# Performance work log

Measured on AMD Instinct MI355X. Metric: run time of the kernel, lower is better.

Reference implementation:

```python
"""Hybrid bidirectional encoder trunk (DEPTH layers), applied to two request batches with shared weights.

Even layers: one combined input projection feeding two parallel mixers -- differential attention
(8 heads, T5 relative-position bias) and FNet-style 2-D Fourier mixing (4 channel groups) --
concatenated into one output projection. Odd layers: short gated convolution mixer.
Every layer is followed by a gated ConvFFN. Sandwich RMSNorm around every sub-layer.

Inputs:  x_prompt (BATCH, SEQ, D_MODEL), x_sample (DEC_BATCH, DEC_SEQ, D_MODEL), weights.
Outputs: (y_prompt (BATCH, SEQ, D_MODEL), y_sample (DEC_BATCH, DEC_SEQ, D_MODEL)).
"""
import math
import jax, jax.numpy as jnp
from jax import lax

D_MODEL = 2048
BATCH = 2
SEQ = 4096
DEPTH = 4
DEC_BATCH = 8
DEC_SEQ = 2048

HEAD_DIM = 64
V_DIM = 2 * HEAD_DIM
ATTN_WIDTH = D_MODEL // 2
N_HEADS = ATTN_WIDTH // V_DIM
FOURIER_WIDTH = D_MODEL - ATTN_WIDTH
N_FGROUPS = 4
FGROUP_DIM = FOURIER_WIDTH // N_FGROUPS
AB_IN_WIDTH = 3 * ATTN_WIDTH + FOURIER_WIDTH
CONV_DIM = D_MODEL
CONV_K = 3
D_FF = (11 * D_MODEL) // 4
NUM_BUCKETS = 32
MAX_DISTANCE = 128
Q_BLOCK = 128
N_AB_LAYERS = (DEPTH + 1) // 2
N_C_LAYERS = DEPTH // 2
EPS = 1e-6


def rms_norm(x, g):
    xf = x.astype(jnp.float32)
    xf = xf * lax.rsqrt(jnp.mean(xf * xf, axis=-1, keepdims=True) + EPS)
    return (xf * g.astype(jnp.float32)).astype(x.dtype)


def dwconv3(x, w):
    """Centred depthwise conv over positions. x: (B, S, C), w: (3, C); zero padding."""
    xp = jnp.pad(x, ((0, 0), (1, 1), (0, 0)))
    return xp[:, :-2] * w[0] + xp[:, 1:-1] * w[1] + xp[:, 2:] * w[2]


def rel_bucket(rel):
    """T5 bidirectional relative-position bucket. rel = key_pos - query_pos (int32)."""
    nb = NUM_BUCKETS // 2
    ret = jnp.where(rel > 0, nb, 0)
    n = jnp.abs(rel)
    max_exact = nb // 2
    nf = jnp.maximum(n, 1).astype(jnp.float32)
    large = max_exact + (jnp.log(nf / max_exact) / math.log(MAX_DISTANCE / max_exact)
                         * (nb - max_exact)).astype(jnp.int32)
    large = jnp.minimum(large, nb - 1)
    return ret + jnp.where(n < max_exact, n, large)


def lambda_init_fn(layer_idx):
    return 0.8 - 0.6 * math.exp(-0.3 * layer_idx)


def diff_attention(q, k, v, rel_bias, lam):
    """q, k: (B, S, H, 2, d); v: (B, S, H, 2d); rel_bias: (NUM_BUCKETS, H); lam: scalar.
    Sweeps 128-query blocks; returns (B, S, H, 2d)."""
    B, S = q.shape[0], q.shape[1]
    nblk = S // Q_BLOCK
    qb = q.reshape(B, nblk, Q_BLOCK, N_HEADS, 2, HEAD_DIM).transpose(1, 0, 2, 3, 4, 5)
    starts = jnp.arange(nblk, dtype=jnp.int32) * Q_BLOCK
    kpos = jnp.arange(S, dtype=jnp.int32)
    scale = HEAD_DIM ** -0.5

    def one_block(args):
        qblk, start = args
        qpos = start + jnp.arange(Q_BLOCK, dtype=jnp.int32)
        bucket = rel_bucket(kpos[None, :] - qpos[:, None])
        bias = jnp.transpose(rel_bias[bucket], (2, 0, 1)).astype(jnp.float32)
        s = jnp.einsum('bqhmd,bkhmd->bhmqk', qblk, k).astype(jnp.float32) * scale
        s = s + bias[None, :, None]
        p = jax.nn.softmax(s, axis=-1)
        a = p[:, :, 0] - lam * p[:, :, 1]
        return jnp.einsum('bhqk,bkhe->bqhe', a.astype(v.dtype), v)

    o = lax.map(one_block, (qb, starts))
    return o.transpose(1, 0, 2, 3, 4).reshape(B, S, N_HEADS, V_DIM)


def mixer_ab(h, w_in, w_out, lq1, lk1, lq2, lk2, subln_g, rel_bias, lambda_init):
    """Parallel differential attention + Fourier mixing. h: (B, S, D)."""
    B, S, _ = h.shape
    z = h @ w_in
    q = z[..., :ATTN_WIDTH].reshape(B, S, N_HEADS, 2, HEAD_DIM)
    k = z[..., ATTN_WIDTH:2 * ATTN_WIDTH].reshape(B, S, N_HEADS, 2, HEAD_DIM)
    v = z[..., 2 * ATTN_WIDTH:3 * ATTN_WIDTH].reshape(B, S, N_HEADS, V_DIM)
    f = z[..., 3 * ATTN_WIDTH:]
    lam = (jnp.exp(jnp.sum(lq1.astype(jnp.float32) * lk1.astype(jnp.float32)))
           - jnp.exp(jnp.sum(lq2.astype(jnp.float32) * lk2.astype(jnp.float32)))
           + lambda_init)
    o = diff_attention(q, k, v, rel_bias, lam)
    o = (rms_norm(o, subln_g) * (1.0 - lambda_init)).reshape(B, S, ATTN_WIDTH)
    fg = f.reshape(B, S, N_FGROUPS, FGROUP_DIM).astype(jnp.float32)
    fo = jnp.real(jnp.fft.fft2(fg, axes=(1, 3), norm='ortho'))
    fo = fo.astype(h.dtype).reshape(B, S, FOURIER_WIDTH)
    return jnp.concatenate([o, fo], axis=-1) @ w_out


def mixer_c(h, w_in, conv_w, w_out):
    """Short gated conv: y = W_out(B * conv3(C * x~)), with [B, C, x~] = W_in h."""
    z = h @ w_in
    bg, cg, xv = jnp.split(z, 3, axis=-1)
    return (bg * dwconv3(cg * xv, conv_w)) @ w_out


def conv_ffn(h, w_gate, w_up, conv_w, conv_b, w_down):
    """Gated MLP with centred depthwise conv between up-projection and activation."""
    g = dwconv3(h @ w_gate, conv_w) + conv_b
    return (jax.nn.silu(g) * (h @ w_up)) @ w_down


def run_trunk(x, rel_bias, norm_pre_mix, norm_post_mix, norm_pre_ffn, norm_post_ffn,
              ab_w_in, ab_w_out, ab_lambda_q1, ab_lambda_k1, ab_lambda_q2, ab_lambda_k2, ab_subln,
              c_w_in, c_conv, c_w_out, ffn_w_gate, ffn_w_up, ffn_conv, ffn_conv_b, ffn_w_down):
    for i in range(DEPTH):
        j = i // 2
        h = rms_norm(x, norm_pre_mix[i])
        if i % 2 == 0:
            m = mixer_ab(h, ab_w_in[j], ab_w_out[j], ab_lambda_q1[j], ab_lambda_k1[j],
                         ab_lambda_q2[j], ab_lambda_k2[j], ab_subln[j], rel_bias,
                         lambda_init_fn(i))
        else:
            m = mixer_c(h, c_w_in[j], c_conv[j], c_w_out[j])
        x = x + rms_norm(m, norm_post_mix[i])
        h = rms_norm(x, norm_pre_ffn[i])
        f = conv_ffn(h, ffn_w_gate[i], ffn_w_up[i], ffn_conv[i], ffn_conv_b[i], ffn_w_down[i])
        x = x + rms_norm(f, norm_post_ffn[i])
    return x


def setup_inputs(seed: int = 0) -> dict:
    key = jax.random.key(seed)
    ks = jax.random.split(key, 24)
    f32 = jnp.float32

    def nrm(k, shape, scale):
        return jax.random.normal(k, shape, f32) * scale

    def gain(k, shape):
        return 1.0 + 0.05 * jax.random.normal(k, shape, f32)

    return {
        "x_prompt": nrm(ks[0], (BATCH, SEQ, D_MODEL), 1.0),
        "x_sample": nrm(ks[1], (DEC_BATCH, DEC_SEQ, D_MODEL), 1.0),
        "rel_bias": nrm(ks[2], (NUM_BUCKETS, N_HEADS), 0.5),
        "norm_pre_mix": gain(ks[3], (DEPTH, D_MODEL)),
        "norm_post_mix": gain(ks[4], (DEPTH, D_MODEL)),
        "norm_pre_ffn": gain(ks[5], (DEPTH, D_MODEL)),
        "norm_post_ffn": gain(ks[6], (DEPTH, D_MODEL)),
        "ab_w_in": nrm(ks[7], (N_AB_LAYERS, D_MODEL, AB_IN_WIDTH), D_MODEL ** -0.5),
        "ab_w_out": nrm(ks[8], (N_AB_LAYERS, D_MODEL, D_MODEL), D_MODEL ** -0.5),
        "ab_lambda_q1": nrm(ks[9], (N_AB_LAYERS, HEAD_DIM), 0.1),
        "ab_lambda_k1": nrm(ks[10], (N_AB_LAYERS, HEAD_DIM), 0.1),
        "ab_lambda_q2": nrm(ks[11], (N_AB_LAYERS, HEAD_DIM), 0.1),
        "ab_lambda_k2": nrm(ks[12], (N_AB_LAYERS, HEAD_DIM), 0.1),
        "ab_subln": gain(ks[13], (N_AB_LAYERS, V_DIM)),
        "c_w_in": nrm(ks[14], (N_C_LAYERS, D_MODEL, 3 * CONV_DIM), D_MODEL ** -0.5),
        "c_conv": nrm(ks[15], (N_C_LAYERS, CONV_K, CONV_DIM), CONV_K ** -0.5),
        "c_w_out": nrm(ks[16], (N_C_LAYERS, CONV_DIM, D_MODEL), CONV_DIM ** -0.5),
        "ffn_w_gate": nrm(ks[17], (DEPTH, D_MODEL, D_FF), D_MODEL ** -0.5),
        "ffn_w_up": nrm(ks[18], (DEPTH, D_MODEL, D_FF), D_MODEL ** -0.5),
        "ffn_conv": nrm(ks[19], (DEPTH, CONV_K, D_FF), CONV_K ** -0.5),
        "ffn_conv_b": nrm(ks[20], (DEPTH, D_FF), 0.02),
        "ffn_w_down": nrm(ks[21], (DEPTH, D_FF, D_MODEL), D_FF ** -0.5),
    }


def reference(x_prompt, x_sample, rel_bias, norm_pre_mix, norm_post_mix, norm_pre_ffn, norm_post_ffn,
              ab_w_in, ab_w_out, ab_lambda_q1, ab_lambda_k1, ab_lambda_q2, ab_lambda_k2, ab_subln,
              c_w_in, c_conv, c_w_out, ffn_w_gate, ffn_w_up, ffn_conv, ffn_conv_b, ffn_w_down):
    y_prompt = run_trunk(x_prompt, rel_bias, norm_pre_mix, norm_post_mix, norm_pre_ffn, norm_post_ffn,
                         ab_w_in, ab_w_out, ab_lambda_q1, ab_lambda_k1, ab_lambda_q2, ab_lambda_k2,
                         ab_subln, c_w_in, c_conv, c_w_out, ffn_w_gate, ffn_w_up, ffn_conv,
                         ffn_conv_b, ffn_w_down)
    y_sample = run_trunk(x_sample, rel_bias, norm_pre_mix, norm_post_mix, norm_pre_ffn, norm_post_ffn,
                         ab_w_in, ab_w_out, ab_lambda_q1, ab_lambda_k1, ab_lambda_q2, ab_lambda_k2,
                         ab_subln, c_w_in, c_conv, c_w_out, ffn_w_gate, ffn_w_up, ffn_conv,
                         ffn_conv_b, ffn_w_down)
    return (y_prompt, y_sample)
```

## Files before the change

### kernel.hip

```cpp
#include <hip/hip_runtime.h>
#include <hip/hip_cooperative_groups.h>
#include <cstdio>
#include <cstdint>
namespace cg = cooperative_groups;

#ifndef MK_ONE_LAUNCH
#define MK_ONE_LAUNCH 1
#endif

#define LAS __attribute__((address_space(3)))
typedef unsigned short bf16_t;
typedef short bf16x8 __attribute__((ext_vector_type(8)));
typedef float f32x4 __attribute__((ext_vector_type(4)));
typedef float f32x16 __attribute__((ext_vector_type(16)));
typedef unsigned u32x4 __attribute__((ext_vector_type(4)));
typedef unsigned u32x2 __attribute__((ext_vector_type(2)));
typedef float f32x2_t __attribute__((ext_vector_type(2)));
typedef __bf16 bf16x2_t __attribute__((ext_vector_type(2)));

constexpr int DM = 2048, NTOK = 24576, NTOK_P = 8192, SEQ_P = 4096, SEQ_S = 2048, DFF = 5632, NLAYER = 4;
constexpr float EPS = 1e-6f;
constexpr float LOG2E = 1.4426950408889634f;
constexpr float QSCALE = 0.125f * LOG2E;

// ... 185 lines not shown
        for (int ai = 0; ai < 2; ++ai)
#pragma unroll
            for (int m = 0; m < 4; ++m) { bf16_t* rowp = p0 + (size_t)(ai * HALF + m * 16) * ldc;
                float rsc = 1.f; if (rsm == 1) rsc = rss_rstd(rs[ai * HALF + wr * 64 + m * 16 + fr]);
#pragma unroll
                for (int bj = 0; bj < 2; ++bj) { const f32x4 v0 = acc[ai][bj][m][0] * cs[bj][0] * rsc, v1 = acc[ai][bj][m][1] * cs[bj][1] * rsc;
                    u32x4 w; w.x = cvtpk(v0[0], v0[1]); w.y = cvtpk(v0[2], v0[3]); w.z = cvtpk(v1[0], v1[1]); w.w = cvtpk(v1[2], v1[3]);
                    *(u32x4*)(rowp + bj * HALF) = w; } }
    }
};
struct AddrPlain { bf16_t* out; int ldc; const rss_t* rss;
    __device__ __forceinline__ void get(const Unit& u, bf16_t*& base, int& l, float& sc, const rss_t*& rs, int& rsm) const { base = out + (size_t)u.pm * 256 * ldc + u.pn * 256; l = ldc; sc = 1.f;
        rs = rss + u.pm * 256; rsm = rss ? 1 : 0; } };
struct AddrAB1 { bf16_t* zqkf; bf16_t* vt; const rss_t* rss;
    __device__ __forceinline__ void get(const Unit& u, bf16_t*& base, int& l, float& sc, const rss_t*& rs, int& rsm) const {
        if (u.z == 0) { base = zqkf + (size_t)u.pm * 256 * 3072 + u.pn * 256; l = 3072; sc = (u.pn < 4) ? QSCALE : 1.f; rs = rss + u.pm * 256; rsm = 1; }
        else { base = vt + (size_t)u.pm * 256 * NTOK + u.pn * 256; l = NTOK; sc = 1.f; rs = rss + u.pn * 256; rsm = 2; } } };
struct AddrF1 { bf16_t* yt;
    __device__ __forceinline__ void get(const Unit& u, bf16_t*& base, int& l, float& sc, const rss_t*& rs, int& rsm) const {
        sc = 1.f; rs = nullptr; rsm = 0; const int g = u.z;
        if (u.pn < 32) { const int b = u.pn >> 4, s0 = (u.pn & 15) * 256; base = yt + ((size_t)(g * 256) * 2 + b) * 8192 + (size_t)u.pm * 4096 + s0; l = 2 * 8192; }
        else { const int t = u.pn * 256 - NTOK_P, b = t >> 11, s0 = t & 2047; base = yt + YT_S_OFF / 2 + ((size_t)(g * 256) * 8 + b) * 4096 + (size_t)u.pm * 2048 + s0; l = 8 * 4096; } } };
struct AddrF2 { bf16_t* cat; int tok0, S;
    __device__ __forceinline__ void get(const Unit& u, bf16_t*& base, int& l, float& sc, const rss_t*& rs, int& rsm) const {
        rs = nullptr; rsm = 0; const int b = u.z >> 2, g = u.z & 3; base = cat + (size_t)(tok0 + b * S + u.pm * 256) * DM + 1024 + g * 256; l = DM; sc = 1.f; } };

struct ProbF1G {
    const char* Hh; const char* Wg; const char* Wu; int K, lda, ldb, G, c;
    __device__ __forceinline__ bool next(int i, Unit& u) const {
        const int L = i * G + c; if (L >= 2304) return false;
        if (L < 2112) { tile_map(L, 96, 22, u.pm, u.pn); u.z = 0; } else { tile_map(L - 2112, 96, 2, u.pm, u.pn); u.z = 1; }
        return true; }
    __device__ __forceinline__ const char* a_ptr(const Unit& u) const { return Hh + (size_t)u.pm * 256 * 2048 * 2; }
    __device__ __forceinline__ const char* b_ptr(const Unit& u) const { return (u.z ? Wu + (size_t)20 * 256 * 2048 * 2 : Wg) + (size_t)u.pn * 256 * 2048 * 2; }
};
struct AddrF1G { bf16_t* gate; bf16_t* upraw; const rss_t* rss;
    __device__ __forceinline__ void get(const Unit& u, bf16_t*& base, int& l, float& sc, const rss_t*& rs, int& rsm) const { sc = 1.f; rs = rss + u.pm * 256;
        if (u.z == 0) { base = gate + (size_t)u.pm * 256 * DFF + u.pn * 256; l = DFF; rsm = 1; } else { base = upraw + (size_t)u.pm * 256 * 512 + u.pn * 256; l = 512; rsm = 0; } } };
struct EpiMulHalves {
    bf16_t* out; int ldc; const rss_t* rss;
    __device__ __forceinline__ void operator()(const f32x4 (&acc)[2][2][4][2], const Unit& u, int wr, int wc, int fr, int fq) const {
        bf16_t* p0 = out + (size_t)(u.pm * 256 + wr * 64 + fr) * ldc + u.pn * 128 + wc * 32 + 8 * fq;
#pragma unroll
        for (int ai = 0; ai < 2; ++ai)
#pragma unroll
            for (int m = 0; m < 4; ++m) { const float r2 = 1.f / ((float)rss[u.pm * 256 + ai * HALF + wr * 64 + m * 16 + fr] * RSS_INV + 1e-6f);
                const f32x4 v0 = acc[ai][0][m][0] * acc[ai][1][m][0] * r2, v1 = acc[ai][0][m][1] * acc[ai][1][m][1] * r2;
                u32x4 w; w.x = cvtpk(v0[0], v0[1]); w.y = cvtpk(v0[2], v0[3]); w.z = cvtpk(v1[0], v1[1]); w.w = cvtpk(v1[2], v1[3]);
                *(u32x4*)(p0 + (size_t)(ai * HALF + m * 16) * ldc) = w; }
    }
};
template <bool SILU> struct EpiConvMul {
    const bf16_t* src; bf16_t* out; const float* cw; const float* cb; int ld;
    unsigned* wcnt; unsigned wtarget; unsigned* tmo; LAS unsigned char* l2;
    __device__ __forceinline__ void operator()(const f32x4 (&acc)[2][2][4][2], const Unit& u, int wr, int wc, int fr, int fq) const {
        if (wcnt) { volatile LAS unsigned* fl = (volatile LAS unsigned*)(l2 + 5120);
            if (*fl == 0u) {
                if (threadIdx.x == 0) { unsigned sp = 0;
                    while (__hip_atomic_load(wcnt, __ATOMIC_RELAXED, __HIP_MEMORY_SCOPE_AGENT) < wtarget) { __builtin_amdgcn_s_sleep(1);
                        if ((++sp & 255u) == 0u) { if (__hip_atomic_load(tmo, __ATOMIC_RELAXED, __HIP_MEMORY_SCOPE_AGENT)) break; if (sp > (1u << 22)) { atomicAdd(tmo, 1u); break; } } }
                    __builtin_amdgcn_fence(__ATOMIC_ACQUIRE, "agent"); }
                asm volatile("s_waitcnt vmcnt(0) lgkmcnt(0)" ::: "memory"); __builtin_amdgcn_s_barrier();
                if (threadIdx.x == 0) *fl = 1u;
                asm volatile("s_waitcnt lgkmcnt(0)" ::: "memory"); __builtin_amdgcn_s_barrier(); asm volatile("" ::: "memory"); } }
        const int lane = threadIdx.x & 63; const int laneR = (lane & 48) | ((lane - 1) & 15), laneL = (lane & 48) | ((lane + 1) & 15);
#pragma unroll
        for (int bj = 0; bj < 2; ++bj) {
            const int c0 = u.pn * 256 + bj * HALF + wc * 32 + 8 * fq;
            float w0[8], w1[8], w2[8], bb[8];
#pragma unroll
            for (int h = 0; h < 2; ++h) { const f32x4 a = *(const f32x4*)(cw + c0 + 4 * h), b = *(const f32x4*)(cw + ld + c0 + 4 * h), c = *(const f32x4*)(cw + 2 * ld + c0 + 4 * h);
                f32x4 d = (f32x4){0.f, 0.f, 0.f, 0.f}; if (SILU) d = *(const f32x4*)(cb + c0 + 4 * h);
#pragma unroll
                for (int e = 0; e < 4; ++e) { w0[4 * h + e] = a[e]; w1[4 * h + e] = b[e]; w2[4 * h + e] = c[e]; bb[4 * h + e] = d[e]; } }
#pragma unroll
            for (int ai = 0; ai < 2; ++ai) {
                u32x4 cur[4], et, eb;
                {
                    const int row0 = u.pm * 256 + ai * HALF + wr * 64;
                    const int smask = row0 < NTOK_P ? (SEQ_P - 1) : (SEQ_S - 1);
                    const bool hp = (row0 & smask) != 0, hn = ((row0 + 63) & smask) != smask;
                    const bf16_t* sp = src + (size_t)(row0 + fr) * ld + c0;
#pragma unroll
                    for (int m = 0; m < 4; ++m) cur[m] = *(const u32x4*)(sp + (size_t)(m * 16) * ld);
                    const bf16_t* s0 = src + (size_t)row0 * ld + c0;
                    et = *(const u32x4*)(hp ? s0 - ld : s0); eb = *(const u32x4*)(hn ? s0 + (size_t)64 * ld : s0);
                    if (!hp) et = (u32x4){0u, 0u, 0u, 0u}; if (!hn) eb = (u32x4){0u, 0u, 0u, 0u};
                }
                asm volatile("" ::: "memory");
                u32x4 Rp = et;
#pragma unroll
                for (int m = 0; m < 4; ++m) {
                    const int row = u.pm * 256 + ai * HALF + wr * 64 + m * 16 + fr;
                    const u32x4 cu = cur[m];
                    u32x4 R, L, Ln;
#pragma unroll
                    for (int e = 0; e < 4; ++e) { R[e] = (unsigned)__shfl((int)cu[e], laneR); L[e] = (unsigned)__shfl((int)cu[e], laneL); }
                    if (m < 3) {
#pragma unroll
                        for (int e = 0; e < 4; ++e) Ln[e] = (unsigned)__shfl((int)cur[m < 3 ? m + 1 : 3][e], laneL);
                    } else Ln = eb;
                    u32x4 pv, nx;
#pragma unroll
                    for (int e = 0; e < 4; ++e) { pv[e] = fr == 0 ? Rp[e] : R[e]; nx[e] = fr == 15 ? Ln[e] : L[e]; }
                    Rp = R;
                    float r[8];
#pragma unroll
                    for (int e = 0; e < 4; ++e) {
                        float g0 = w0[2 * e] * bflo(pv[e]) + w1[2 * e] * bflo(cu[e]) + w2[2 * e] * bflo(nx[e]) + bb[2 * e];
                        float g1 = w0[2 * e + 1] * bfhi(pv[e]) + w1[2 * e + 1] * bfhi(cu[e]) + w2[2 * e + 1] * bfhi(nx[e]) + bb[2 * e + 1];
                        if (SILU) { g0 = g0 * __builtin_amdgcn_rcpf(1.f + __builtin_amdgcn_exp2f(-g0 * LOG2E)); g1 = g1 * __builtin_amdgcn_rcpf(1.f + __builtin_amdgcn_exp2f(-g1 * LOG2E)); }
                        r[2 * e] = g0 * acc[ai][bj][m][e >> 1][(2 * e) & 3]; r[2 * e + 1] = g1 * acc[ai][bj][m][e >> 1][(2 * e + 1) & 3]; }
                    u32x4 w; w.x = cvtpk(r[0], r[1]); w.y = cvtpk(r[2], r[3]); w.z = cvtpk(r[4], r[5]); w.w = cvtpk(r[6], r[7]);
                    *(u32x4*)(out + (size_t)row * ld + c0) = w; }
                asm volatile("" ::: "memory");
            }
            asm volatile("" ::: "memory");
// ... 85 lines not shown
    const int lane = tid & 63, w = __builtin_amdgcn_readfirstlane(tid >> 6), g = w & 3, mp = w >> 2, r32 = lane & 31, hi = lane >> 5;
    LAS float* bt = (LAS float*)(lds + LDS_BT);
    if (tid < 257) bt[tid] = biasT[h * 260 + tid];
    const float cL = biasT[h * 260], cR = biasT[h * 260 + 256];
    bf16x8 qr[4];
    { const bf16_t* qp = zqkf + (size_t)(tokbase + q0 + 32 * g + r32) * 3072 + h * 128 + mp * 64 + 8 * hi;
#pragma unroll
      for (int d0 = 0; d0 < 4; ++d0) qr[d0] = *(const bf16x8*)(qp + 16 * d0); }
    const int NT = S >> 6;
    unsigned voff[5];
#pragma unroll
    for (int k = 0; k < 5; ++k) { const int q = w + 8 * k; const int sp = q < 9 ? q : (q < 18 ? q - 9 : q - 18); const int ci = sp * 64 + lane; const int row = ci / 9; int ch = ci - row * 9; ch = ch > 7 ? 7 : ch;
        voff[k] = q < 18 ? (unsigned)(row * 3072 + ch * 8) * 2u : (q < 36 ? (unsigned)(row * NTOK + ch * 8) * 2u : 0u); }
    const char* kg0 = (const char*)(zqkf + (size_t)tokbase * 3072 + 1024 + h * 128);
    const char* vg0 = (const char*)(Vt + (size_t)(h * 128) * NTOK + tokbase);
#define AT_DMA(t, stg) do { const char* kb0_ = kg0 + (size_t)(t) * (64 * 3072 * 2); const char* vb0_ = vg0 + (size_t)(t) * 128; \
        _Pragma("unroll") for (int k = 0; k < 5; ++k) { const int q = w + 8 * k; const char* b_ = q < 9 ? kb0_ : (q < 18 ? kb0_ + 128 : (q < 36 ? vb0_ : kb0_)); \
            const int d_ = q < 36 ? (stg) * AT_STAGE + q * 1024 : 3 * AT_STAGE + (q - 36) * 1024; \
            __builtin_amdgcn_global_load_lds((const unsigned*)(b_ + voff[k]), (LAS unsigned*)(lds + d_), 16, 0, 0); } } while (0)
    AT_DMA(0, 0); if (1 < NT) AT_DMA(1, 1);
    asm volatile("s_waitcnt vmcnt(0)" ::: "memory");
    __syncthreads();
    float m_run = -INFINITY, l_run = 0.f;
    f32x16 o[4];
#pragma unroll
    for (int d = 0; d < 4; ++d)
#pragma unroll
        for (int r = 0; r < 16; ++r) o[d][r] = 0.f;
    const int kap = 16 * ((r32 >> 2) & 1) + (r32 & 3) + 4 * (r32 >> 3);
    const int qw0 = q0 + 32 * g, qpos = qw0 + r32;
    f32x16 p1; bf16x8 pw0, pw1;
    f32x16 negm; float cfold = 1e30f;
    m_run = 0.f;
#pragma unroll
    for (int r = 0; r < 16; ++r) negm[r] = 0.f;
#pragma unroll
    for (int r = 0; r < 16; ++r) p1[r] = 0.f;
    pw0 = (bf16x8){0, 0, 0, 0, 0, 0, 0, 0}; pw1 = pw0;
#define AT_BARV5() asm volatile("s_waitcnt vmcnt(5) lgkmcnt(0)\n\ts_barrier" ::: "memory")
#define AT_BARV0() asm volatile("s_waitcnt vmcnt(0) lgkmcnt(0)\n\ts_barrier" ::: "memory")
#define AT_BAR() asm volatile("s_waitcnt lgkmcnt(0)\n\ts_barrier" ::: "memory")
#define AT_X(t, STAGE_OP) do { \
        LAS const unsigned char* st_ = lds + so; LAS const unsigned char* kb_ = st_ + mp * AT_K1 + kap * AT_PITCH + hi * 16; \
        bf16x8 ka_[4], kc_[4]; \
        ka_[0] = *(const LAS bf16x8*)(kb_); ka_[1] = *(const LAS bf16x8*)(kb_ + 32 * AT_PITCH); ka_[2] = *(const LAS bf16x8*)(kb_ + 32); ka_[3] = *(const LAS bf16x8*)(kb_ + 32 * AT_PITCH + 32); \
        __builtin_amdgcn_sched_barrier(0); \
        STAGE_OP; \
        kc_[0] = *(const LAS bf16x8*)(kb_ + 64); kc_[1] = *(const LAS bf16x8*)(kb_ + 32 * AT_PITCH + 64); kc_[2] = *(const LAS bf16x8*)(kb_ + 96); kc_[3] = *(const LAS bf16x8*)(kb_ + 32 * AT_PITCH + 96); \
        __builtin_amdgcn_sched_barrier(0); \
        const int k0_ = (t) * 64; const bool farl_ = k0_ + 63 - qw0 <= -128, farr_ = k0_ - (qw0 + 31) >= 128; \
        const float c_ = farl_ ? cL : (farr_ ? cR : 0.f); \
        if (c_ != cfold) { cfold = c_; _Pragma("unroll") for (int r = 0; r < 16; ++r) negm[r] = c_ - m_run; } \
        f32x16 p0_; \
        p0_ = __builtin_amdgcn_mfma_f32_32x32x16_bf16(ka_[0], qr[0], negm, 0, 0, 0); p1 = __builtin_amdgcn_mfma_f32_32x32x16_bf16(ka_[1], qr[0], negm, 0, 0, 0); \
        p0_ = __builtin_amdgcn_mfma_f32_32x32x16_bf16(ka_[2], qr[1], p0_, 0, 0, 0); p1 = __builtin_amdgcn_mfma_f32_32x32x16_bf16(ka_[3], qr[1], p1, 0, 0, 0); \
        p0_ = __builtin_amdgcn_mfma_f32_32x32x16_bf16(kc_[0], qr[2], p0_, 0, 0, 0); p1 = __builtin_amdgcn_mfma_f32_32x32x16_bf16(kc_[1], qr[2], p1, 0, 0, 0); \
        p0_ = __builtin_amdgcn_mfma_f32_32x32x16_bf16(kc_[2], qr[3], p0_, 0, 0, 0); p1 = __builtin_amdgcn_mfma_f32_32x32x16_bf16(kc_[3], qr[3], p1, 0, 0, 0); \
        if (!farl_ && !farr_) { const int rb_ = k0_ + 16 * hi - qpos + 128; \
            _Pragma("unroll") for (int r = 0; r < 16; ++r) { const int i0 = min(max(rb_ + r, 0), 256), i1 = min(max(rb_ + 32 + r, 0), 256); \
                p0_[r] += bt[i0]; p1[r] += bt[i1]; } } \
        float tm_ = fmaxf(p0_[0], p1[0]); \
        _Pragma("unroll") for (int r = 1; r < 16; ++r) tm_ = fmaxf(tm_, fmaxf(p0_[r], p1[r])); \
        { auto rr_ = __builtin_amdgcn_permlane32_swap(__float_as_uint(tm_), __float_as_uint(tm_), false, false);     \
          tm_ = fmaxf(__uint_as_float(rr_[0]), __uint_as_float(rr_[1])); }                   \
          \
          \
        if ((t) == 0 || __any(tm_ > 8.f)) { const float dl_ = (t) == 0 ? tm_ : fmaxf(tm_, 0.f); const float al_ = (t) == 0 ? 0.f : __builtin_amdgcn_exp2f(-dl_); m_run += dl_; l_run *= al_; \
            _Pragma("unroll") for (int r = 0; r < 16; ++r) { p0_[r] -= dl_; p1[r] -= dl_; negm[r] = c_ - m_run; } \
            _Pragma("unroll") for (int d = 0; d < 4; ++d) _Pragma("unroll") for (int r = 0; r < 16; ++r) o[d][r] *= al_; } \
        float ls_ = 0.f; \
        _Pragma("unroll") for (int r = 0; r < 16; ++r) { p0_[r] = __builtin_amdgcn_exp2f(p0_[r]); ls_ += p0_[r]; } \
        l_run += ls_; \
        u32x4 a_, b_; \
        a_.x = cvtpk(p0_[0], p0_[1]); a_.y = cvtpk(p0_[2], p0_[3]); a_.z = cvtpk(p0_[4], p0_[5]); a_.w = cvtpk(p0_[6], p0_[7]); \
        b_.x = cvtpk(p0_[8], p0_[9]); b_.y = cvtpk(p0_[10], p0_[11]); b_.z = cvtpk(p0_[12], p0_[13]); b_.w = cvtpk(p0_[14], p0_[15]); \
        pw0 = __builtin_bit_cast(bf16x8, a_); pw1 = __builtin_bit_cast(bf16x8, b_); } while (0)
#define AT_VRD(dst, db) do { LAS const unsigned char* vd_ = vb_ + (db) * 32 * AT_PITCH; dst[0] = *(const LAS bf16x8*)(vd_); dst[1] = *(const LAS bf16x8*)(vd_ + 16); \
        dst[2] = *(const LAS bf16x8*)(vd_ + 64); dst[3] = *(const LAS bf16x8*)(vd_ + 80); __builtin_amdgcn_sched_barrier(0); } while (0)
#define AT_PV(f, db) do { o[db] = __builtin_amdgcn_mfma_f32_32x32x16_bf16(f[0], pw0, o[db], 0, 0, 0); o[db] = __builtin_amdgcn_mfma_f32_32x32x16_bf16(f[1], pw1, o[db], 0, 0, 0); \
        o[db] = __builtin_amdgcn_mfma_f32_32x32x16_bf16(f[2], pw2_, o[db], 0, 0, 0); o[db] = __builtin_amdgcn_mfma_f32_32x32x16_bf16(f[3], pw3_, o[db], 0, 0, 0); __builtin_amdgcn_sched_barrier(0); } while (0)
#define AT_V2(dst, i, db, off) dst[i] = *(const LAS bf16x8*)(vb_ + (db) * 32 * AT_PITCH + (off))
#define AT_E4(b) do { _Pragma("unroll") for (int r = (b); r < (b) + 4; ++r) { p1[r] = __builtin_amdgcn_exp2f(p1[r]); ls_ += p1[r]; } } while (0)
#define AT_Y(t, STAGE_OP) do { \
          \
          \
        LAS const unsigned char* vb_ = lds + so + AT_V + r32 * AT_PITCH + hi * 32; \
        bf16x8 fa_[4], fb_[4]; float ls_ = 0.f; \
        AT_V2(fa_, 0, 0, 0); AT_V2(fa_, 1, 0, 16); AT_V2(fa_, 2, 1, 0); AT_V2(fa_, 3, 1, 16); __builtin_amdgcn_sched_barrier(0); \
        STAGE_OP; \
        AT_V2(fb_, 0, 2, 0); AT_V2(fb_, 1, 2, 16); AT_V2(fb_, 2, 3, 0); AT_V2(fb_, 3, 3, 16); __builtin_amdgcn_sched_barrier(0); \
        o[0] = __builtin_amdgcn_mfma_f32_32x32x16_bf16(fa_[0], pw0, o[0], 0, 0, 0); o[1] = __builtin_amdgcn_mfma_f32_32x32x16_bf16(fa_[2], pw0, o[1], 0, 0, 0); AT_E4(0); __builtin_amdgcn_sched_barrier(0); \
        o[0] = __builtin_amdgcn_mfma_f32_32x32x16_bf16(fa_[1], pw1, o[0], 0, 0, 0); o[1] = __builtin_amdgcn_mfma_f32_32x32x16_bf16(fa_[3], pw1, o[1], 0, 0, 0); AT_E4(4); __builtin_amdgcn_sched_barrier(0); \
        AT_V2(fa_, 0, 0, 64); AT_V2(fa_, 1, 0, 80); AT_V2(fa_, 2, 1, 64); AT_V2(fa_, 3, 1, 80); __builtin_amdgcn_sched_barrier(0); \
        o[2] = __builtin_amdgcn_mfma_f32_32x32x16_bf16(fb_[0], pw0, o[2], 0, 0, 0); o[3] = __builtin_amdgcn_mfma_f32_32x32x16_bf16(fb_[2], pw0, o[3], 0, 0, 0); AT_E4(8); __builtin_amdgcn_sched_barrier(0); \
        o[2] = __builtin_amdgcn_mfma_f32_32x32x16_bf16(fb_[1], pw1, o[2], 0, 0, 0); o[3] = __builtin_amdgcn_mfma_f32_32x32x16_bf16(fb_[3], pw1, o[3], 0, 0, 0); AT_E4(12); \
        l_run += ls_; \
        u32x4 c2_, d2_; \
        c2_.x = cvtpk(p1[0], p1[1]); c2_.y = cvtpk(p1[2], p1[3]); c2_.z = cvtpk(p1[4], p1[5]); c2_.w = cvtpk(p1[6], p1[7]); \
        d2_.x = cvtpk(p1[8], p1[9]); d2_.y = cvtpk(p1[10], p1[11]); d2_.z = cvtpk(p1[12], p1[13]); d2_.w = cvtpk(p1[14], p1[15]); \
        const bf16x8 pw2_ = __builtin_bit_cast(bf16x8, c2_), pw3_ = __builtin_bit_cast(bf16x8, d2_); __builtin_amdgcn_sched_barrier(0); \
        AT_V2(fb_, 0, 2, 64); AT_V2(fb_, 1, 2, 80); AT_V2(fb_, 2, 3, 64); AT_V2(fb_, 3, 3, 80); __builtin_amdgcn_sched_barrier(0); \
        o[0] = __builtin_amdgcn_mfma_f32_32x32x16_bf16(fa_[0], pw2_, o[0], 0, 0, 0); o[1] = __builtin_amdgcn_mfma_f32_32x32x16_bf16(fa_[2], pw2_, o[1], 0, 0, 0); \
        o[0] = __builtin_amdgcn_mfma_f32_32x32x16_bf16(fa_[1], pw3_, o[0], 0, 0, 0); o[1] = __builtin_amdgcn_mfma_f32_32x32x16_bf16(fa_[3], pw3_, o[1], 0, 0, 0); __builtin_amdgcn_sched_barrier(0); \
        o[2] = __builtin_amdgcn_mfma_f32_32x32x16_bf16(fb_[0], pw2_, o[2], 0, 0, 0); o[3] = __builtin_amdgcn_mfma_f32_32x32x16_bf16(fb_[2], pw2_, o[3], 0, 0, 0); \
        o[2] = __builtin_amdgcn_mfma_f32_32x32x16_bf16(fb_[1], pw3_, o[2], 0, 0, 0); o[3] = __builtin_amdgcn_mfma_f32_32x32x16_bf16(fb_[3], pw3_, o[3], 0, 0, 0); __builtin_amdgcn_sched_barrier(0); } while (0)
    int so = 0, s2 = 2;
    if (mp == 0) {
        for (int t = 0; t < NT; ++t) {
            AT_X(t, (void)0); AT_BAR();
            AT_Y(t, if (t + 2 < NT) AT_DMA(t + 2, s2)); if (t + 2 < NT) AT_BARV5(); else AT_BARV0();
            so = so == 2 * AT_STAGE ? 0 : so + AT_STAGE; s2 = s2 == 2 ? 0 : s2 + 1;
        }
        AT_BAR();
    } else {
        AT_BAR();
        for (int t = 0; t < NT; ++t) {
            AT_X(t, if (t + 2 < NT) AT_DMA(t + 2, s2)); if (t + 2 < NT) AT_BARV5(); else AT_BARV0();
            AT_Y(t, (void)0); AT_BAR();
            so = so == 2 * AT_STAGE ? 0 : so + AT_STAGE; s2 = s2 == 2 ? 0 : s2 + 1;
        }
    }
#undef AT_X
#undef AT_Y
#undef AT_VRD
#undef AT_PV
#undef AT_V2
#undef AT_E4
#undef AT_BAR
#undef AT_BARV5
#undef AT_BARV0
#undef AT_DMA
    l_run += __shfl_xor(l_run, 32);
    const float inv = 1.f / l_run;
    LAS float* X = (LAS float*)lds + g * 4096;
    if (mp == 1) { const float f = inv * lam;
#pragma unroll
        for (int d = 0; d < 4; ++d)
#pragma unroll
            for (int r = 0; r < 16; ++r) X[(d * 16 + r) * 64 + lane] = o[d][r] * f; }
    __syncthreads();
    if (mp == 0) {
        float ss = 0.f;
#pragma unroll
        for (int d = 0; d < 4; ++d)
#pragma unroll
            for (int r = 0; r < 16; ++r) { const float v = o[d][r] * inv - X[(d * 16 + r) * 64 + lane]; o[d][r] = v; ss += v * v; }
        ss += __shfl_xor(ss, 32);
        const float rs = __builtin_amdgcn_rsqf(ss * (1.f / 128.f) + EPS) * oscale;
        bf16_t* op = cat + (size_t)(tokbase + qpos) * DM + h * 128 + 4 * hi;
#pragma unroll
        for (int d = 0; d < 4; ++d)
#pragma unroll
            for (int rq = 0; rq < 4; ++rq) { const int dv = 32 * d + 8 * rq; const f32x4 gn = *(const f32x4*)(subln + dv + 4 * hi);
                u32x2 wv; wv.x = cvtpk(o[d][4 * rq] * rs * gn[0], o[d][4 * rq + 1] * rs * gn[1]); wv.y = cvtpk(o[d][4 * rq + 2] * rs * gn[2], o[d][4 * rq + 3] * rs * gn[3]);
                *(u32x2*)(op + dv) = wv; }
    }
    __syncthreads();
}
// ... 177 lines not shown
                pg8::ProbAB1 P{(const char*)H, (const char*)(WBM + WB_QKF), (const char*)(WBM + WB_V), DM, DM, DM, G, bx};
                pg8::EpiStore<pg8::AddrAB1> E{{zqkf, vt, (const rss_t*)(ws + WS_RSS) + (size_t)(2 * layer) * NTOK}};
                pg8::gemm_phase(lds, P, E);
            }
            PH_END;
            if (PH_ON) { KARGS; AB_PTRS;
                pg8::ProbF1 P{(const char*)(ws + WS_DFTC), (const char*)(zqkf + 2048), 256, 256, 3072, G, bx};
                pg8::EpiStore<pg8::AddrF1> E{{yt}};
                pg8::gemm_phase(lds, P, E);
            }
            PH_END;
            if (PH_ON) { KARGS; AB_PTRS;
                const float lam = biasT[8 * 260 + 2 * j], lam_init = biasT[8 * 260 + 2 * j + 1];
                const float* subln = A->in[I_SUBLN] + j * 128;
#ifdef PROBE_ATTN2
                for (int rep_ = 0; rep_ < 2; ++rep_) {
#else
                {
#endif
                for (int u = vcu; u < 512; u += G) { const int bh = u >> 5, qb = u & 31;
                    attn_unit(lds, zqkf, vt, cat, biasT, subln, lam, 1.f - lam_init, (bh >> 3) * SEQ_P, SEQ_P, bh & 7, qb * 128); }
                for (int u = vcu; u < 1024; u += G) { const int bh = u >> 4, qb = u & 15;
                    attn_unit(lds, zqkf, vt, cat, biasT, subln, lam, 1.f - lam_init, NTOK_P + (bh >> 3) * SEQ_S, SEQ_S, bh & 7, qb * 128); }
                }
                {
                    int firstP, cntP, firstS, cntS;
                    if (G == 256) { firstP = vcu; cntP = vcu < 128 ? 1 : 0; firstS = (vcu - 128) * 2; cntS = vcu >= 128 ? 2 : 0; }
                    else { const int per = (128 + G - 1) / G; firstP = vcu * per; cntP = firstP >= 128 ? 0 : (128 - firstP < per ? 128 - firstP : per);
                           const int per2 = (256 + G - 1) / G; firstS = vcu * per2; cntS = firstS >= 256 ? 0 : (256 - firstS < per2 ? 256 - firstS : per2); }
                    pg8::ProbF2 PP{(const char*)(ws + WS_CS4), (const char*)yt, 2 * SEQ_P, 2 * SEQ_P, 2 * 2 * SEQ_P, 2, 16, firstP, cntP};
                    pg8::EpiStore<pg8::AddrF2> EP{{cat, 0, SEQ_P}};
                    pg8::gemm_phase(lds, PP, EP);
                    pg8::ProbF2 PS{(const char*)(ws + WS_CS2), (const char*)yt + YT_S_OFF, 2 * SEQ_S, 2 * SEQ_S, 8 * 2 * SEQ_S, 8, 8, firstS, cntS};
                    pg8::EpiStore<pg8::AddrF2> ES{{cat, NTOK_P, SEQ_S}};
                    pg8::gemm_phase(lds, PS, ES);
                }
            }
            PH_END;
            if (PH_ON) { KARGS; AB_PTRS;
                CONV_FFN(layer);
                FUSED_OUT(cat, WBM + WB_OUT, DM, 2 * layer, A->in[I_NPOST_MIX] + layer * DM, false, (const rss_t*)nullptr);
            }
            PH_END;
        } else {
#define C_PTRS bf16_t* pbuf = (bf16_t*)(SCR + SC_P); bf16_t* ubuf = (bf16_t*)(SCR + SC_U); bf16_t* Mbuf = (bf16_t*)(SCR + SC_CM); (void)pbuf; (void)ubuf; (void)Mbuf
            if (PH_ON) { KARGS; C_PTRS;
                pg8::ProbSimple P{(const char*)H, (const char*)(WBM + WB_CX), DM, DM, DM, NTOK / 256, 4096 / 256, G, bx};
                pg8::EpiMulHalves E{pbuf, DM, (const rss_t*)(ws + WS_RSS) + (size_t)(2 * layer) * NTOK};
                pg8::gemm_phase(lds, P, E);
            }
            PH_END;
            if (PH_ON) { KARGS; C_PTRS;
                pg8::ProbSimple P{(const char*)H, (const char*)(WBM + WB_CB), DM, DM, DM, NTOK / 256, DM / 256, G, bx};
                pg8::EpiConvMul<false> E{pbuf, ubuf, A->in[I_C_CONV] + (size_t)j * 3 * DM, nullptr, DM, nullptr, 0u, nullptr, lds + LDS_EPI};
                pg8::gemm_phase(lds, P, E);
            }
            PH_END;
            if (PH_ON) { KARGS; C_PTRS;
                CONV_FFN(layer);
                FUSED_OUT(ubuf, WBM + WB_COUT, DM, 2 * layer, A->in[I_NPOST_MIX] + layer * DM, false, (const rss_t*)(ws + WS_RSS) + (size_t)(2 * layer) * NTOK);
            }
            PH_END;
        }
#define F_PTRS bf16_t* gate = (bf16_t*)(SCR + SC_GATE); bf16_t* act = (bf16_t*)(SCR + SC_ACT); bf16_t* fm = (bf16_t*)(SCR + SC_FM); (void)gate; (void)act; (void)fm
        if (PH_ON) { KARGS; F_PTRS;
          {
            bf16_t* upraw = (bf16_t*)(WBM + 34 * MiB);
            pg8::ProbF1G P{(const char*)H, (const char*)(WBF + WB_G), (const char*)(WBF + WB_U), DM, DM, DM, G, bx};
            pg8::EpiStore<pg8::AddrF1G> E{{gate, upraw, (const rss_t*)(ws + WS_RSS) + (size_t)(2 * layer + 1) * NTOK}};
            pg8::gemm_phase(lds, P, E);
          }
          unsigned* hc = (unsigned*)(ws + WS_BAR) + 3520 + layer * 16;
          asm volatile("s_waitcnt vmcnt(0)" ::: "memory"); __syncthreads();
          if (tid == 0) { *(volatile LAS unsigned*)(lds + LDS_EPI + 5120) = 0u; __builtin_amdgcn_fence(__ATOMIC_RELEASE, "agent"); asm volatile("s_waitcnt vmcnt(0)" ::: "memory"); (void)xb_add(hc, 1u); }
          __syncthreads();
          {
            pg8::ProbSimple P{(const char*)H, (const char*)(WBF + WB_U), DM, DM, DM, NTOK / 256, 20, G, bx};
            pg8::EpiConvMul<true> E{gate, act, A->in[I_F_CONV] + (size_t)layer * 3 * DFF, A->in[I_F_CONVB] + (size_t)layer * DFF, DFF, hc, (unsigned)G, (unsigned*)(ws + WS_BAR) + XB_TMO, lds + LDS_EPI};
            pg8::gemm_phase(lds, P, E);
            const int nfull = (96 * 20) / G, rem = 96 * 20 - nfull * G;
            if (bx >= rem) {
                const bf16_t* upraw = (const bf16_t*)(WBM + 34 * MiB);
                const float* cw = A->in[I_F_CONV] + (size_t)layer * 3 * DFF; const float* cb = A->in[I_F_CONVB] + (size_t)layer * DFF;
                const int nth = (G - rem) * 512, t0 = (bx - rem) * 512 + tid;
                for (int idx = t0; idx < NTOK * 64; idx += nth) {
                    const int row = idx >> 6, c0 = 5120 + (idx & 63) * 8;
                    const int smask = row < NTOK_P ? (SEQ_P - 1) : (SEQ_S - 1);
                    const bool hp = (row & smask) != 0, hn = (row & smask) != smask;
                    const bf16_t* sp = gate + (size_t)row * DFF + c0;
                    const u32x4 cu = *(const u32x4*)sp; u32x4 pv = *(const u32x4*)(hp ? sp - DFF : sp), nx = *(const u32x4*)(hn ? sp + DFF : sp);
                    if (!hp) pv = (u32x4){0u, 0u, 0u, 0u}; if (!hn) nx = (u32x4){0u, 0u, 0u, 0u};
                    const u32x4 up = *(const u32x4*)(upraw + (size_t)row * 512 + (c0 - 5120));
                    float r[8];
#pragma unroll
                    for (int e = 0; e < 4; ++e) {
                        const f32x2_t w0 = *(const f32x2_t*)(cw + c0 + 2 * e), w1 = *(const f32x2_t*)(cw + DFF + c0 + 2 * e), w2 = *(const f32x2_t*)(cw + 2 * DFF + c0 + 2 * e), bb = *(const f32x2_t*)(cb + c0 + 2 * e);
                        float g0 = w0[0] * bflo(pv[e]) + w1[0] * bflo(cu[e]) + w2[0] * bflo(nx[e]) + bb[0];
                        float g1 = w0[1] * bfhi(pv[e]) + w1[1] * bfhi(cu[e]) + w2[1] * bfhi(nx[e]) + bb[1];
                        g0 = g0 * __builtin_amdgcn_rcpf(1.f + __builtin_amdgcn_exp2f(-g0 * LOG2E)); g1 = g1 * __builtin_amdgcn_rcpf(1.f + __builtin_amdgcn_exp2f(-g1 * LOG2E));
                        r[2 * e] = g0 * bflo(up[e]); r[2 * e + 1] = g1 * bfhi(up[e]); }
                    u32x4 w; w.x = cvtpk(r[0], r[1]); w.y = cvtpk(r[2], r[3]); w.z = cvtpk(r[4], r[5]); w.w = cvtpk(r[6], r[7]);
                    *(u32x4*)(act + (size_t)row * DFF + c0) = w;
                }
            }
          }
        }
        PH_END;
        if (PH_ON) { KARGS; F_PTRS;
            const bool lastl = layer == NLAYER - 1;
            if (!lastl) { if (((layer + 1) & 1) == 0) CONV_AB((layer + 1) >> 1); else CONV_C((layer + 1) >> 1); }
            FUSED_OUT(act, WBF + WB_D, DFF, 2 * layer + 1, A->in[I_NPOST_FFN] + layer * DM, lastl, (const rss_t*)(ws + WS_RSS) + (size_t)(2 * layer + 1) * NTOK);
        }
        PH_END;
    }
}
constexpr int N_PHASES = 1 + 2 * (4 + 2) + 2 * (3 + 2);

extern "C" void kernel_launch(void* const* d_in, const int* in_sizes, int n_in, void* d_out, int out_size, void* d_ws, size_t ws_size, hipStream_t stream) {
    static int grid = 0;
    if (grid == 0) {
        if (n_in != 22 || out_size != NTOK * DM || ws_size < WS_END) { fprintf(stderr, "kernel_launch: unexpected shapes (n_in %d out %d ws %zu)\n", n_in, out_size, ws_size); grid = -1; return; }
        int dev = 0, cus = 0, per_cu = 0;
        hipGetDevice(&dev); hipDeviceGetAttribute(&cus, hipDeviceAttributeMultiprocessorCount, dev);
        if (hipFuncSetAttribute((const void*)mk_fwd, hipFuncAttributeMaxDynamicSharedMemorySize, LDS_BYTES) != hipSuccess) { fprintf(stderr, "kernel_launch: hipFuncSetAttribute failed\n"); grid = -1; return; }
        if (hipOccupancyMaxActiveBlocksPerMultiprocessor(&per_cu, (const void*)mk_fwd, 512, LDS_BYTES) != hipSuccess || per_cu < 1) { fprintf(stderr, "kernel_launch: occupancy query says %d\n", per_cu); per_cu = 1; }
        (void)hipGetLastError();
        grid = cus;
        if (grid != 256) { fprintf(stderr, "kernel_launch: built for a 256-CU device (got %d)\n", cus); grid = -1; return; }
    }
    if (grid < 0) return;
    Args a{};
    for (int i = 0; i < 22; ++i) a.in[i] = (const float*)d_in[i];
    a.out = (float*)d_out; a.ws = (unsigned char*)d_ws;
#if MK_ONE_LAUNCH
    if (hipMemsetAsync((char*)d_ws + ZERO_OFF, 0, ZERO_BYTES, stream) != hipSuccess) { fprintf(stderr, "kernel_launch: memset failed\n"); return; }
    static_assert(WS_RSS + RSS_BYTES <= ZERO_OFF + ZERO_BYTES && WS_RSS >= ZERO_OFF, "row sums inside the zeroed region");
    a.ph_lo = 0; a.ph_hi = N_PHASES;
    void* params[] = {&a};
    hipError_t e = hipLaunchCooperativeKernel((const void*)mk_fwd, dim3(grid), dim3(512), params, LDS_BYTES, stream);
    if (e != hipSuccess) fprintf(stderr, "kernel_launch: cooperative launch failed: %s (grid %d)\n", hipGetErrorString(e), grid);
#else
    for (int p = 0; p < N_PHASES; ++p) {
        a.ph_lo = p; a.ph_hi = p + 1;
        hipLaunchKernelGGL(mk_fwd, dim3(grid), dim3(512), LDS_BYTES, stream, a);
    }
#endif
}
```

Baseline: 10.71 ms.

## Replace FFN counter wait with full phase barrier; add MFMA setprio in attention

The FFN gate GEMM and the conv-multiply GEMM move back into separate phases divided by the grid-wide barrier. This drops the per-block spin-wait on an atomic counter inside the conv epilogue, along with its timeout logic and LDS flag. Separately, the attention inner loop wraps its MFMA groups in s_setprio(1)/s_setprio(0) so matrix instructions win issue arbitration over other waves. The split adds a grid barrier per layer and removes the overlap the counter wait allowed.

```diff
diff --git a/kernel.hip b/kernel.hip
--- a/kernel.hip
+++ b/kernel.hip
@@ -261,17 +261,7 @@
 };
 template <bool SILU> struct EpiConvMul {
     const bf16_t* src; bf16_t* out; const float* cw; const float* cb; int ld;
-    unsigned* wcnt; unsigned wtarget; unsigned* tmo; LAS unsigned char* l2;
     __device__ __forceinline__ void operator()(const f32x4 (&acc)[2][2][4][2], const Unit& u, int wr, int wc, int fr, int fq) const {
-        if (wcnt) { volatile LAS unsigned* fl = (volatile LAS unsigned*)(l2 + 5120);
-            if (*fl == 0u) {
-                if (threadIdx.x == 0) { unsigned sp = 0;
-                    while (__hip_atomic_load(wcnt, __ATOMIC_RELAXED, __HIP_MEMORY_SCOPE_AGENT) < wtarget) { __builtin_amdgcn_s_sleep(1);
-                        if ((++sp & 255u) == 0u) { if (__hip_atomic_load(tmo, __ATOMIC_RELAXED, __HIP_MEMORY_SCOPE_AGENT)) break; if (sp > (1u << 22)) { atomicAdd(tmo, 1u); break; } } }
-                    __builtin_amdgcn_fence(__ATOMIC_ACQUIRE, "agent"); }
-                asm volatile("s_waitcnt vmcnt(0) lgkmcnt(0)" ::: "memory"); __builtin_amdgcn_s_barrier();
-                if (threadIdx.x == 0) *fl = 1u;
-                asm volatile("s_waitcnt lgkmcnt(0)" ::: "memory"); __builtin_amdgcn_s_barrier(); asm volatile("" ::: "memory"); } }
         const int lane = threadIdx.x & 63; const int laneR = (lane & 48) | ((lane - 1) & 15), laneL = (lane & 48) | ((lane + 1) & 15);
 #pragma unroll
         for (int bj = 0; bj < 2; ++bj) {
@@ -463,10 +453,12 @@
         const float c_ = farl_ ? cL : (farr_ ? cR : 0.f); \
         if (c_ != cfold) { cfold = c_; _Pragma("unroll") for (int r = 0; r < 16; ++r) negm[r] = c_ - m_run; } \
         f32x16 p0_; \
+        __builtin_amdgcn_s_setprio(1); \
         p0_ = __builtin_amdgcn_mfma_f32_32x32x16_bf16(ka_[0], qr[0], negm, 0, 0, 0); p1 = __builtin_amdgcn_mfma_f32_32x32x16_bf16(ka_[1], qr[0], negm, 0, 0, 0); \
         p0_ = __builtin_amdgcn_mfma_f32_32x32x16_bf16(ka_[2], qr[1], p0_, 0, 0, 0); p1 = __builtin_amdgcn_mfma_f32_32x32x16_bf16(ka_[3], qr[1], p1, 0, 0, 0); \
         p0_ = __builtin_amdgcn_mfma_f32_32x32x16_bf16(kc_[0], qr[2], p0_, 0, 0, 0); p1 = __builtin_amdgcn_mfma_f32_32x32x16_bf16(kc_[1], qr[2], p1, 0, 0, 0); \
         p0_ = __builtin_amdgcn_mfma_f32_32x32x16_bf16(kc_[2], qr[3], p0_, 0, 0, 0); p1 = __builtin_amdgcn_mfma_f32_32x32x16_bf16(kc_[3], qr[3], p1, 0, 0, 0); \
+        __builtin_amdgcn_s_setprio(0); \
         if (!farl_ && !farr_) { const int rb_ = k0_ + 16 * hi - qpos + 128; \
             _Pragma("unroll") for (int r = 0; r < 16; ++r) { const int i0 = min(max(rb_ + r, 0), 256), i1 = min(max(rb_ + 32 + r, 0), 256); \
                 p0_[r] += bt[i0]; p1[r] += bt[i1]; } } \
@@ -500,21 +492,21 @@
         AT_V2(fa_, 0, 0, 0); AT_V2(fa_, 1, 0, 16); AT_V2(fa_, 2, 1, 0); AT_V2(fa_, 3, 1, 16); __builtin_amdgcn_sched_barrier(0); \
         STAGE_OP; \
         AT_V2(fb_, 0, 2, 0); AT_V2(fb_, 1, 2, 16); AT_V2(fb_, 2, 3, 0); AT_V2(fb_, 3, 3, 16); __builtin_amdgcn_sched_barrier(0); \
-        o[0] = __builtin_amdgcn_mfma_f32_32x32x16_bf16(fa_[0], pw0, o[0], 0, 0, 0); o[1] = __builtin_amdgcn_mfma_f32_32x32x16_bf16(fa_[2], pw0, o[1], 0, 0, 0); AT_E4(0); __builtin_amdgcn_sched_barrier(0); \
-        o[0] = __builtin_amdgcn_mfma_f32_32x32x16_bf16(fa_[1], pw1, o[0], 0, 0, 0); o[1] = __builtin_amdgcn_mfma_f32_32x32x16_bf16(fa_[3], pw1, o[1], 0, 0, 0); AT_E4(4); __builtin_amdgcn_sched_barrier(0); \
+        __builtin_amdgcn_s_setprio(1); o[0] = __builtin_amdgcn_mfma_f32_32x32x16_bf16(fa_[0], pw0, o[0], 0, 0, 0); o[1] = __builtin_amdgcn_mfma_f32_32x32x16_bf16(fa_[2], pw0, o[1], 0, 0, 0); __builtin_amdgcn_s_setprio(0); AT_E4(0); __builtin_amdgcn_sched_barrier(0); \
+        __builtin_amdgcn_s_setprio(1); o[0] = __builtin_amdgcn_mfma_f32_32x32x16_bf16(fa_[1], pw1, o[0], 0, 0, 0); o[1] = __builtin_amdgcn_mfma_f32_32x32x16_bf16(fa_[3], pw1, o[1], 0, 0, 0); __builtin_amdgcn_s_setprio(0); AT_E4(4); __builtin_amdgcn_sched_barrier(0); \
         AT_V2(fa_, 0, 0, 64); AT_V2(fa_, 1, 0, 80); AT_V2(fa_, 2, 1, 64); AT_V2(fa_, 3, 1, 80); __builtin_amdgcn_sched_barrier(0); \
-        o[2] = __builtin_amdgcn_mfma_f32_32x32x16_bf16(fb_[0], pw0, o[2], 0, 0, 0); o[3] = __builtin_amdgcn_mfma_f32_32x32x16_bf16(fb_[2], pw0, o[3], 0, 0, 0); AT_E4(8); __builtin_amdgcn_sched_barrier(0); \
-        o[2] = __builtin_amdgcn_mfma_f32_32x32x16_bf16(fb_[1], pw1, o[2], 0, 0, 0); o[3] = __builtin_amdgcn_mfma_f32_32x32x16_bf16(fb_[3], pw1, o[3], 0, 0, 0); AT_E4(12); \
+        __builtin_amdgcn_s_setprio(1); o[2] = __builtin_amdgcn_mfma_f32_32x32x16_bf16(fb_[0], pw0, o[2], 0, 0, 0); o[3] = __builtin_amdgcn_mfma_f32_32x32x16_bf16(fb_[2], pw0, o[3], 0, 0, 0); __builtin_amdgcn_s_setprio(0); AT_E4(8); __builtin_amdgcn_sched_barrier(0); \
+        __builtin_amdgcn_s_setprio(1); o[2] = __builtin_amdgcn_mfma_f32_32x32x16_bf16(fb_[1], pw1, o[2], 0, 0, 0); o[3] = __builtin_amdgcn_mfma_f32_32x32x16_bf16(fb_[3], pw1, o[3], 0, 0, 0); __builtin_amdgcn_s_setprio(0); AT_E4(12); \
         l_run += ls_; \
         u32x4 c2_, d2_; \
         c2_.x = cvtpk(p1[0], p1[1]); c2_.y = cvtpk(p1[2], p1[3]); c2_.z = cvtpk(p1[4], p1[5]); c2_.w = cvtpk(p1[6], p1[7]); \
         d2_.x = cvtpk(p1[8], p1[9]); d2_.y = cvtpk(p1[10], p1[11]); d2_.z = cvtpk(p1[12], p1[13]); d2_.w = cvtpk(p1[14], p1[15]); \
         const bf16x8 pw2_ = __builtin_bit_cast(bf16x8, c2_), pw3_ = __builtin_bit_cast(bf16x8, d2_); __builtin_amdgcn_sched_barrier(0); \
         AT_V2(fb_, 0, 2, 64); AT_V2(fb_, 1, 2, 80); AT_V2(fb_, 2, 3, 64); AT_V2(fb_, 3, 3, 80); __builtin_amdgcn_sched_barrier(0); \
-        o[0] = __builtin_amdgcn_mfma_f32_32x32x16_bf16(fa_[0], pw2_, o[0], 0, 0, 0); o[1] = __builtin_amdgcn_mfma_f32_32x32x16_bf16(fa_[2], pw2_, o[1], 0, 0, 0); \
-        o[0] = __builtin_amdgcn_mfma_f32_32x32x16_bf16(fa_[1], pw3_, o[0], 0, 0, 0); o[1] = __builtin_amdgcn_mfma_f32_32x32x16_bf16(fa_[3], pw3_, o[1], 0, 0, 0); __builtin_amdgcn_sched_barrier(0); \
-        o[2] = __builtin_amdgcn_mfma_f32_32x32x16_bf16(fb_[0], pw2_, o[2], 0, 0, 0); o[3] = __builtin_amdgcn_mfma_f32_32x32x16_bf16(fb_[2], pw2_, o[3], 0, 0, 0); \
-        o[2] = __builtin_amdgcn_mfma_f32_32x32x16_bf16(fb_[1], pw3_, o[2], 0, 0, 0); o[3] = __builtin_amdgcn_mfma_f32_32x32x16_bf16(fb_[3], pw3_, o[3], 0, 0, 0); __builtin_amdgcn_sched_barrier(0); } while (0)
+        __builtin_amdgcn_s_setprio(1); o[0] = __builtin_amdgcn_mfma_f32_32x32x16_bf16(fa_[0], pw2_, o[0], 0, 0, 0); o[1] = __builtin_amdgcn_mfma_f32_32x32x16_bf16(fa_[2], pw2_, o[1], 0, 0, 0); __builtin_amdgcn_s_setprio(0); \
+        __builtin_amdgcn_s_setprio(1); o[0] = __builtin_amdgcn_mfma_f32_32x32x16_bf16(fa_[1], pw3_, o[0], 0, 0, 0); o[1] = __builtin_amdgcn_mfma_f32_32x32x16_bf16(fa_[3], pw3_, o[1], 0, 0, 0); __builtin_amdgcn_s_setprio(0); __builtin_amdgcn_sched_barrier(0); \
+        __builtin_amdgcn_s_setprio(1); o[2] = __builtin_amdgcn_mfma_f32_32x32x16_bf16(fb_[0], pw2_, o[2], 0, 0, 0); o[3] = __builtin_amdgcn_mfma_f32_32x32x16_bf16(fb_[2], pw2_, o[3], 0, 0, 0); __builtin_amdgcn_s_setprio(0); \
+        __builtin_amdgcn_s_setprio(1); o[2] = __builtin_amdgcn_mfma_f32_32x32x16_bf16(fb_[1], pw3_, o[2], 0, 0, 0); o[3] = __builtin_amdgcn_mfma_f32_32x32x16_bf16(fb_[3], pw3_, o[3], 0, 0, 0); __builtin_amdgcn_s_setprio(0); __builtin_amdgcn_sched_barrier(0); } while (0)
     int so = 0, s2 = 2;
     if (mp == 0) {
         for (int t = 0; t < NT; ++t) {
@@ -798,7 +790,7 @@
             PH_END;
             if (PH_ON) { KARGS; C_PTRS;
                 pg8::ProbSimple P{(const char*)H, (const char*)(WBM + WB_CB), DM, DM, DM, NTOK / 256, DM / 256, G, bx};
-                pg8::EpiConvMul<false> E{pbuf, ubuf, A->in[I_C_CONV] + (size_t)j * 3 * DM, nullptr, DM, nullptr, 0u, nullptr, lds + LDS_EPI};
+                pg8::EpiConvMul<false> E{pbuf, ubuf, A->in[I_C_CONV] + (size_t)j * 3 * DM, nullptr, DM};
                 pg8::gemm_phase(lds, P, E);
             }
             PH_END;
@@ -810,19 +802,15 @@
         }
 #define F_PTRS bf16_t* gate = (bf16_t*)(SCR + SC_GATE); bf16_t* act = (bf16_t*)(SCR + SC_ACT); bf16_t* fm = (bf16_t*)(SCR + SC_FM); (void)gate; (void)act; (void)fm
         if (PH_ON) { KARGS; F_PTRS;
-          {
             bf16_t* upraw = (bf16_t*)(WBM + 34 * MiB);
             pg8::ProbF1G P{(const char*)H, (const char*)(WBF + WB_G), (const char*)(WBF + WB_U), DM, DM, DM, G, bx};
             pg8::EpiStore<pg8::AddrF1G> E{{gate, upraw, (const rss_t*)(ws + WS_RSS) + (size_t)(2 * layer + 1) * NTOK}};
             pg8::gemm_phase(lds, P, E);
-          }
-          unsigned* hc = (unsigned*)(ws + WS_BAR) + 3520 + layer * 16;
-          asm volatile("s_waitcnt vmcnt(0)" ::: "memory"); __syncthreads();
-          if (tid == 0) { *(volatile LAS unsigned*)(lds + LDS_EPI + 5120) = 0u; __builtin_amdgcn_fence(__ATOMIC_RELEASE, "agent"); asm volatile("s_waitcnt vmcnt(0)" ::: "memory"); (void)xb_add(hc, 1u); }
-          __syncthreads();
-          {
+        }
+        PH_END;
+        if (PH_ON) { KARGS; F_PTRS;
             pg8::ProbSimple P{(const char*)H, (const char*)(WBF + WB_U), DM, DM, DM, NTOK / 256, 20, G, bx};
-            pg8::EpiConvMul<true> E{gate, act, A->in[I_F_CONV] + (size_t)layer * 3 * DFF, A->in[I_F_CONVB] + (size_t)layer * DFF, DFF, hc, (unsigned)G, (unsigned*)(ws + WS_BAR) + XB_TMO, lds + LDS_EPI};
+            pg8::EpiConvMul<true> E{gate, act, A->in[I_F_CONV] + (size_t)layer * 3 * DFF, A->in[I_F_CONVB] + (size_t)layer * DFF, DFF};
             pg8::gemm_phase(lds, P, E);
             const int nfull = (96 * 20) / G, rem = 96 * 20 - nfull * G;
             if (bx >= rem) {
@@ -849,7 +837,6 @@
                     *(u32x4*)(act + (size_t)row * DFF + c0) = w;
                 }
             }
-          }
         }
         PH_END;
         if (PH_ON) { KARGS; F_PTRS;
@@ -860,7 +847,7 @@
         PH_END;
     }
 }
-constexpr int N_PHASES = 1 + 2 * (4 + 2) + 2 * (3 + 2);
+constexpr int N_PHASES = 1 + 2 * (4 + 3) + 2 * (3 + 3);
 
 extern "C" void kernel_launch(void* const* d_in, const int* in_sizes, int n_in, void* d_out, int out_size, void* d_ws, size_t ws_size, hipStream_t stream) {
     static int grid = 0;
```

After: 10.64 ms. No clear change (-0.6%).
